# Kernel tuning notes

Measured on AMD Instinct MI355X. Metric: run time of the kernel, lower is better.

## Reference

```python
import math
import jax, jax.numpy as jnp
from jax import lax


D_MODEL = 1024
BATCH = 4
SEQ = 8192
DEPTH = 2

A_HEADS = 4
A_HEAD_DIM = 64
A_V_DIM = 2 * A_HEAD_DIM
A_WIDTH = A_HEADS * A_V_DIM
A_COLS = 3 * A_WIDTH
R_HEAD = 64
R_WIDTH = D_MODEL - A_WIDTH
R_HEADS = R_WIDTH // R_HEAD
N_DIR = 2
DECAY_LORA = 64
ICL_LORA = 64
GATE_LORA = 128
R_COLS = 3 * R_WIDTH + N_DIR * (DECAY_LORA + ICL_LORA) + GATE_LORA
R_SPLITS = (R_WIDTH, 2 * R_WIDTH, 3 * R_WIDTH,
            3 * R_WIDTH + N_DIR * DECAY_LORA,
            3 * R_WIDTH + N_DIR * (DECAY_LORA + ICL_LORA))
IN_COLS = A_COLS + R_COLS
D_FF = 4 * D_MODEL
ROPE_THETA = 10000.0
Q_BLOCK = 128
NORM_EPS = 1e-6
SUBLN_EPS = 1e-5
GN_EPS = 64e-5
N_MOD = 6


def rmsnorm(x, g, eps=NORM_EPS):
    x32 = x.astype(jnp.float32)
    y = x32 * lax.rsqrt(jnp.mean(x32 * x32, axis=-1, keepdims=True) + eps)
    return (y * g.astype(jnp.float32)).astype(x.dtype)


def rope_tables(seq, dim):
    inv = 1.0 / (ROPE_THETA ** (jnp.arange(0, dim, 2, dtype=jnp.float32) / dim))
    ang = jnp.arange(seq, dtype=jnp.float32)[:, None] * inv[None, :]
    return jnp.cos(ang), jnp.sin(ang)


def apply_rope(t, cos, sin):
    t32 = t.astype(jnp.float32)
    half = t.shape[-1] // 2
    t1, t2 = t32[..., :half], t32[..., half:]
    c = cos[None, :, None, None, :]
    s = sin[None, :, None, None, :]
    return jnp.concatenate([t1 * c - t2 * s, t1 * s + t2 * c], axis=-1).astype(t.dtype)


def diff_attention(zq, zk, zv, lam_q1, lam_k1, lam_q2, lam_k2, subln_w, lam_init):
    f32 = jnp.float32
    B, S, _ = zq.shape
    q = zq.reshape(B, S, A_HEADS, 2, A_HEAD_DIM)
    k = zk.reshape(B, S, A_HEADS, 2, A_HEAD_DIM)
    v = zv.reshape(B, S, A_HEADS, A_V_DIM)
    cos, sin = rope_tables(S, A_HEAD_DIM)
    q = apply_rope(q, cos, sin)
    k = apply_rope(k, cos, sin)
    lam = (jnp.exp(jnp.sum(lam_q1.astype(f32) * lam_k1.astype(f32)))
           - jnp.exp(jnp.sum(lam_q2.astype(f32) * lam_k2.astype(f32))) + lam_init)
    n_blocks = S // Q_BLOCK
    qb = q.reshape(B, n_blocks, Q_BLOCK, A_HEADS, 2, A_HEAD_DIM).swapaxes(0, 1)
    scale = A_HEAD_DIM ** -0.5

    def block(q_blk):
        s = jnp.einsum('bqhcd,bkhcd->bhcqk', q_blk, k).astype(f32) * scale
        p = jax.nn.softmax(s, axis=-1)
        w = p[:, :, 0] - lam * p[:, :, 1]
        return jnp.einsum('bhqk,bkhe->bqhe', w.astype(v.dtype), v)

    o = lax.map(block, qb)
    o = o.swapaxes(0, 1).reshape(B, S, A_HEADS, A_V_DIM).astype(f32)
    o = o * lax.rsqrt(jnp.mean(o * o, axis=-1, keepdims=True) + SUBLN_EPS)
    o = o * subln_w.astype(f32) * (1.0 - lam_init)
    return o.reshape(B, S, A_WIDTH).astype(zq.dtype)


def centred_shift_mix(z, mu):
    zp = jnp.pad(z, ((0, 0), (1, 1), (0, 0)))
    nb = 0.5 * (zp[:, :-2] + zp[:, 2:])
    return z + mu.astype(z.dtype) * (nb - z)


def rwkv7_step(state, inp):
    r_t, w_t, k_t, v_t, kk_t, a_t = inp
    sa = jnp.einsum('dbhvk,dbhk->dbhv', state, kk_t)
    state = (state * w_t[..., None, :]
             - sa[..., :, None] * (kk_t * a_t)[..., None, :]
             + v_t[..., :, None] * k_t[..., None, :])
    y = jnp.einsum('dbhvk,dbhk->dbhv', state, r_t)
    return state, y


def rwkv7_bidirectional(z, mu, w0, w2, a0, a2, g2, k_k, k_a, r_k, lnx_w, lnx_b):
    f32 = jnp.float32
    B, S, _ = z.shape
    z = centred_shift_mix(z, mu)
    r, k, v, zd, za, zg = jnp.split(z.astype(f32), R_SPLITS, axis=-1)
    zd = zd.reshape(B, S, N_DIR, DECAY_LORA)
    za = za.reshape(B, S, N_DIR, ICL_LORA)
    wl = w0.astype(f32) + jnp.einsum('bsdr,drc->bsdc', jnp.tanh(zd), w2.astype(f32))
    wl = -jax.nn.softplus(-wl) - 0.5
    decay = jnp.exp(-jnp.exp(wl))
    a = jax.nn.sigmoid(a0.astype(f32) + jnp.einsum('bsdr,drc->bsdc', za, a2.astype(f32)))
    g = jnp.einsum('bsr,rc->bsc', jax.nn.sigmoid(zg), g2.astype(f32))
    heads = lambda t: t.reshape(t.shape[:-1] + (R_HEADS, R_HEAD))
    kk = heads(k * k_k.astype(f32))
    kk = kk / jnp.maximum(jnp.sqrt(jnp.sum(kk * kk, axis=-1, keepdims=True)), 1e-12)
    kd = k[:, :, None, :] * (1.0 + (a - 1.0) * k_a.astype(f32))
    rh, vh = heads(r), heads(v)
    decay_h, a_h, kd_h = heads(decay), heads(a), heads(kd)

    def dir_shared(t):
        return jnp.stack([t, jnp.flip(t, 1)], 0).transpose(2, 0, 1, 3, 4)

    def dir_own(t):
        return jnp.stack([t[:, :, 0], jnp.flip(t[:, :, 1], 1)], 0).transpose(2, 0, 1, 3, 4)

    xs = (dir_shared(rh), dir_own(decay_h), dir_own(kd_h),
          dir_shared(vh), dir_shared(kk), dir_own(a_h))
    state0 = jnp.zeros((N_DIR, B, R_HEADS, R_HEAD, R_HEAD), f32)
    _, ys = lax.scan(rwkv7_step, state0, xs)
    y = (ys[:, 0] + jnp.flip(ys[:, 1], 0)).transpose(1, 0, 2, 3)
    mean = jnp.mean(y, axis=-1, keepdims=True)
    var = jnp.mean(jnp.square(y - mean), axis=-1, keepdims=True)
    y = ((y - mean) * lax.rsqrt(var + GN_EPS)).reshape(B, S, R_WIDTH)
    y = y * lnx_w.astype(f32) + lnx_b.astype(f32)
    bonus = jnp.sum(rh[:, :, None] * kd_h * r_k.astype(f32), axis=-1, keepdims=True) * vh[:, :, None]
    y = y + jnp.sum(bonus, axis=2).reshape(B, S, R_WIDTH)
    return (y * g).astype(z.dtype)


def setup_inputs(seed: int = 0) -> dict:
    key = jax.random.key(seed)
    ks = iter(jax.random.split(key, 32))
    L, D, f32 = DEPTH, D_MODEL, jnp.float32

    def nrm(shape, scale):
        return jax.random.normal(next(ks), shape, f32) * scale

    x = nrm((BATCH, SEQ, D), 1.0)
    c = nrm((BATCH, D), 1.0)
    w_ada = nrm((L, D, N_MOD * D), 0.5 * D ** -0.5)
    b_ada = nrm((L, N_MOD * D), 0.02)
    norm1 = 1.0 + nrm((L, D), 0.02)
    norm2 = 1.0 + nrm((L, D), 0.02)
    w_in = nrm((L, D, IN_COLS), D ** -0.5)
    w_out = nrm((L, D, D), D ** -0.5)
    lam_q1 = nrm((L, A_HEAD_DIM), 0.1)
    lam_k1 = nrm((L, A_HEAD_DIM), 0.1)
    lam_q2 = nrm((L, A_HEAD_DIM), 0.1)
    lam_k2 = nrm((L, A_HEAD_DIM), 0.1)
    subln_w = 1.0 + nrm((L, A_V_DIM), 0.02)
    tshift_mu = jax.random.uniform(next(ks), (L, R_COLS), f32)
    ramp = (jnp.arange(R_WIDTH, dtype=f32) / (R_WIDTH - 1)) ** 0.9
    decay_w0 = (-6.0 + 5.0 * ramp + 0.5)[None, None, :] + nrm((L, N_DIR, R_WIDTH), 0.3)
    decay_w2 = nrm((L, N_DIR, DECAY_LORA, R_WIDTH), 0.5 * DECAY_LORA ** -0.5)
    icl_a0 = nrm((L, N_DIR, R_WIDTH), 0.3)
    icl_a2 = nrm((L, N_DIR, ICL_LORA, R_WIDTH), ICL_LORA ** -0.5)
    gate_g2 = nrm((L, GATE_LORA, R_WIDTH), GATE_LORA ** -0.5)
    k_k = 0.85 + nrm((L, R_WIDTH), 0.05)
    k_a = 1.0 + nrm((L, R_WIDTH), 0.05)
    r_k = nrm((L, R_HEADS, R_HEAD), 0.1)
    lnx_w = 1.0 + nrm((L, R_WIDTH), 0.02)
    lnx_b = nrm((L, R_WIDTH), 0.02)
    w_up = nrm((L, D, D_FF), D ** -0.5)
    w_down = nrm((L, D_FF, D), D_FF ** -0.5)
    norm_f = 1.0 + nrm((D,), 0.02)
    return {'x': x, 'c': c, 'w_ada': w_ada, 'b_ada': b_ada, 'norm1': norm1, 'norm2': norm2,
            'w_in': w_in, 'w_out': w_out, 'lam_q1': lam_q1, 'lam_k1': lam_k1,
            'lam_q2': lam_q2, 'lam_k2': lam_k2, 'subln_w': subln_w, 'tshift_mu': tshift_mu,
            'decay_w0': decay_w0, 'decay_w2': decay_w2, 'icl_a0': icl_a0, 'icl_a2': icl_a2,
            'gate_g2': gate_g2, 'k_k': k_k, 'k_a': k_a, 'r_k': r_k, 'lnx_w': lnx_w,
            'lnx_b': lnx_b, 'w_up': w_up, 'w_down': w_down, 'norm_f': norm_f}


def reference(x, c, w_ada, b_ada, norm1, norm2, w_in, w_out, lam_q1, lam_k1, lam_q2, lam_k2,
              subln_w, tshift_mu, decay_w0, decay_w2, icl_a0, icl_a2, gate_g2, k_k, k_a, r_k,
              lnx_w, lnx_b, w_up, w_down, norm_f):
    for l in range(DEPTH):
        lam_init = 0.8 - 0.6 * math.exp(-0.3 * l)
        mod = jax.nn.silu(c) @ w_ada[l] + b_ada[l]
        sh1, sc1, gt1, sh2, sc2, gt2 = [m[:, None, :] for m in jnp.split(mod, N_MOD, axis=-1)]
        h = rmsnorm(x, norm1[l]) * (1.0 + sc1) + sh1
        proj = jnp.einsum('bsd,dc->bsc', h, w_in[l])
        zq = proj[..., :A_WIDTH]
        zk = proj[..., A_WIDTH:2 * A_WIDTH]
        zv = proj[..., 2 * A_WIDTH:A_COLS]
        zr = proj[..., A_COLS:]
        att = diff_attention(zq, zk, zv, lam_q1[l], lam_k1[l], lam_q2[l], lam_k2[l],
                             subln_w[l], lam_init)
        rec = rwkv7_bidirectional(zr, tshift_mu[l], decay_w0[l], decay_w2[l], icl_a0[l],
                                  icl_a2[l], gate_g2[l], k_k[l], k_a[l], r_k[l],
                                  lnx_w[l], lnx_b[l])
        mix = jnp.einsum('bsd,de->bse', jnp.concatenate([att, rec], axis=-1), w_out[l])
        x = x + gt1 * mix
        h = rmsnorm(x, norm2[l]) * (1.0 + sc2) + sh2
        u = jnp.square(jax.nn.relu(jnp.einsum('bsd,df->bsf', h, w_up[l])))
        x = x + gt2 * jnp.einsum('bsf,fd->bsd', u, w_down[l])
    return rmsnorm(x, norm_f)
```

## Files before the change

kernel.hip:

```cpp
#include <hip/hip_runtime.h>
#include <hip/hip_bf16.h>
#include <hip/hip_cooperative_groups.h>
#include <cstdio>
#include <cmath>
namespace cg = cooperative_groups;

#define DEVI __device__ __forceinline__
using bf16 = __hip_bfloat16;
typedef short bf16x8 __attribute__((ext_vector_type(8)));
typedef short s16x4 __attribute__((ext_vector_type(4)));
typedef float f32x16 __attribute__((ext_vector_type(16)));
typedef float f32x4 __attribute__((ext_vector_type(4)));
typedef unsigned u32x4 __attribute__((ext_vector_type(4)));
typedef unsigned u32x2 __attribute__((ext_vector_type(2)));
typedef float f32x2 __attribute__((ext_vector_type(2)));

constexpr int NTOK = 32768, SEQ = 8192, DM = 1024, LDP = 3456, DFF = 4096;
constexpr int NTHR = 512;
constexpr size_t MiB = 1024 * 1024;
constexpr size_t OFF_WT_IN = 0;
constexpr size_t OFF_WT_OUT = OFF_WT_IN + (size_t)3456 * 1024 * 2;
constexpr size_t OFF_WT_UP = OFF_WT_OUT + (size_t)1024 * 1024 * 2;
constexpr size_t OFF_WT_DOWN = OFF_WT_UP + (size_t)4096 * 1024 * 2;
constexpr size_t OFF_W2T = OFF_WT_DOWN + (size_t)4096 * 1024 * 2;
constexpr size_t OFF_A2T = OFF_W2T + (size_t)2 * 512 * 64 * 2;
constexpr size_t OFF_G2T = OFF_A2T + (size_t)2 * 512 * 64 * 2;
constexpr size_t OFF_U = 26 * MiB;
constexpr size_t OFF_ZL = OFF_U + 216 * MiB;
constexpr size_t OFF_H = OFF_U + 256 * MiB;
constexpr size_t OFF_OMW = OFF_H + 64 * MiB;
constexpr size_t OFF_A = OFF_OMW + 64 * MiB;
constexpr size_t OFF_G = OFF_A + 64 * MiB;
constexpr size_t OFF_MOD = OFF_G + 32 * MiB;
constexpr size_t OFF_COS = OFF_MOD + 1 * MiB;
constexpr size_t OFF_SIN = OFF_COS + 1 * MiB;
constexpr size_t OFF_BAR = OFF_SIN + 1 * MiB;
constexpr size_t WS_NEED = OFF_BAR + 1 * MiB;
constexpr int LDS_BYTES = 131072;

struct Params {
  const float *x, *c, *w_ada, *b_ada, *norm1, *norm2, *w_in, *w_out, *lam_q1, *lam_k1, *lam_q2, *lam_k2, *subln_w, *tshift_mu,
      *decay_w0, *decay_w2, *icl_a0, *icl_a2, *gate_g2, *k_k, *k_a, *r_k, *lnx_w, *lnx_b, *w_up, *w_down, *norm_f;
  float* out;
  char* ws;
  float inv_freq[32];
};

DEVI void grid_barrier(unsigned* bar, unsigned& target) {
  asm volatile("s_waitcnt vmcnt(0) lgkmcnt(0)" ::: "memory");
  __syncthreads();
  target += gridDim.x;
  if (threadIdx.x == 0) {
    __builtin_amdgcn_fence(__ATOMIC_RELEASE, "agent");
    asm volatile("s_waitcnt vmcnt(0)" ::: "memory");
    __hip_atomic_fetch_add(bar, 1u, __ATOMIC_RELAXED, __HIP_MEMORY_SCOPE_AGENT);
    while (__hip_atomic_load(bar, __ATOMIC_RELAXED, __HIP_MEMORY_SCOPE_AGENT) < target) __builtin_amdgcn_s_sleep(2);
    __builtin_amdgcn_fence(__ATOMIC_ACQUIRE, "agent");
    asm volatile("s_waitcnt vmcnt(0)" ::: "memory");
  }
  __syncthreads();
}
#define GSYNC() grid_barrier(gbar, gtarget)
struct Params;
#define SBAR() __builtin_amdgcn_sched_barrier(0)
#define GAS __attribute__((address_space(1)))
#define LAS __attribute__((address_space(3)))
template <class T> DEVI T* launder(T* q) { unsigned long long u = (unsigned long long)q; asm volatile("" : "+v"(u)); return (T*)(GAS T*)u; }
DEVI char* ws_launder(char* w) { return launder(w); }
#define WSV(p) ws_launder((p).ws)
DEVI int tid_opaque() { int t = threadIdx.x; asm volatile("" : "+v"(t)); return t; }
DEVI int crow(int r, int hi) { return (r & 3) + 8 * (r >> 2) + 4 * hi; }
DEVI unsigned cvtpk(float lo, float hi) {
  unsigned r; asm volatile("v_cvt_pk_bf16_f32 %0, %1, %2" : "=v"(r) : "v"(lo), "v"(hi)); return r;
}
DEVI unsigned short f2bf(float x) { return (unsigned short)(cvtpk(x, 0.f) & 0xffffu); }
DEVI float bf2f(unsigned short u) { return __uint_as_float(((unsigned)u) << 16); }
DEVI float bflo(unsigned u) { return __uint_as_float(u << 16); }
DEVI float bfhi(unsigned u) { return __uint_as_float(u & 0xffff0000u); }
template <int CTRL> DEVI float dppf(float x) {
  return __builtin_bit_cast(float, __builtin_amdgcn_mov_dpp(__builtin_bit_cast(int, x), CTRL, 0xf, 0xf, true));
}
DEVI float red8(float x) { x += dppf<0xB1>(x); x += dppf<0x4E>(x); x += dppf<0x141>(x); return x; }
DEVI float red16(float x) { x = red8(x); x += dppf<0x128>(x); return x; }
DEVI float red64(float x) { x = red16(x); x += __shfl_xor(x, 16); x += __shfl_xor(x, 32); return x; }
DEVI float sigmoidf_(float x) { return 1.f / (1.f + __expf(-x)); }
DEVI void unpack8(u32x4 v, float* f) {
  f[0] = bflo(v[0]); f[1] = bfhi(v[0]); f[2] = bflo(v[1]); f[3] = bfhi(v[1]);
  f[4] = bflo(v[2]); f[5] = bfhi(v[2]); f[6] = bflo(v[3]); f[7] = bfhi(v[3]);
}
DEVI u32x4 pack8(const float* f) {
  u32x4 w = {cvtpk(f[0], f[1]), cvtpk(f[2], f[3]), cvtpk(f[4], f[5]), cvtpk(f[6], f[7])}; return w;
}

DEVI void phase_mod(const Params& p, char* lds) {
  float* sc = (float*)lds;
  float* red = sc + 4096;
  const int tid = tid_opaque(), w = tid >> 6, lane = tid & 63;
  for (int i = tid; i < 4096; i += NTHR) { float v = p.c[i]; sc[i] = v / (1.f + expf(-v)); }
  __syncthreads();
  float* mod = (float*)(WSV(p) + OFF_MOD);
  for (int it = blockIdx.x; it < 192; it += gridDim.x) {
    const int l = it / 96, col = (it % 96) * 64 + lane;
    const float* W = p.w_ada + (size_t)l * 1024 * 6144 + col;
    float a0 = 0, a1 = 0, a2 = 0, a3 = 0;
    for (int k = w * 128; k < w * 128 + 128; ++k) {
      float wv = W[(size_t)k * 6144];
      a0 += sc[k] * wv; a1 += sc[1024 + k] * wv; a2 += sc[2048 + k] * wv; a3 += sc[3072 + k] * wv;
    }
    red[(w * 4 + 0) * 64 + lane] = a0; red[(w * 4 + 1) * 64 + lane] = a1;
    red[(w * 4 + 2) * 64 + lane] = a2; red[(w * 4 + 3) * 64 + lane] = a3;
    __syncthreads();
    if (tid < 256) {
      const int bb = tid >> 6; float s = 0;
      for (int ww = 0; ww < 8; ++ww) s += red[(ww * 4 + bb) * 64 + lane];
      mod[(l * 4 + bb) * 6144 + col] = s + p.b_ada[l * 6144 + col];
    }
    __syncthreads();
  }
}

DEVI void phase_rope(const Params& p) {
  float* cosT = (float*)(WSV(p) + OFF_COS); float* sinT = (float*)(WSV(p) + OFF_SIN);
  for (int idx = blockIdx.x * NTHR + tid_opaque(); idx < SEQ * 32; idx += gridDim.x * NTHR) {
    const int pos = idx >> 5, i = idx & 31;
    const float ang = (float)pos * p.inv_freq[i];
    double q = (double)ang * 0.15915494309189533577; q -= floor(q);
    const float f = (float)q;
    cosT[idx] = __builtin_amdgcn_cosf(f); sinT[idx] = __builtin_amdgcn_sinf(f);
  }
}

DEVI void conv_tile(const float* __restrict__ src, int ldsrc, bf16* __restrict__ dst, int lddst, int k0, int n0, float* tile) {
  const int tid = tid_opaque();
#pragma unroll
  for (int ps = 0; ps < 2; ++ps) {
    const int k = ps * 32 + (tid >> 4), n = (tid & 15) * 4;
    const f32x4 v = *(const f32x4*)&src[(size_t)(k0 + k) * ldsrc + n0 + n];
    tile[k * 65 + n + 0] = v[0]; tile[k * 65 + n + 1] = v[1]; tile[k * 65 + n + 2] = v[2]; tile[k * 65 + n + 3] = v[3];
  }
  __syncthreads();
  {
    const int n = tid >> 3, kc = (tid & 7) * 8; float f[8];
#pragma unroll
    for (int j = 0; j < 8; ++j) f[j] = tile[(kc + j) * 65 + n];
    *(u32x4*)&dst[(size_t)(n0 + n) * lddst + k0 + kc] = pack8(f);
  }
  __syncthreads();
}
DEVI void phase_conv(const Params& p, int l, char* lds) {
  float* tile = (float*)lds;
  for (int it = blockIdx.x; it < 3216; it += gridDim.x) {
    const float* src; bf16* dst; int K, N, t = it;
    char* wsb = launder(p.ws);
    if (t < 864) { src = p.w_in + (size_t)l * 1024 * 3456; dst = (bf16*)(wsb + OFF_WT_IN); K = 1024; N = 3456; }
    else if ((t -= 864) < 256) { src = p.w_out + (size_t)l * 1024 * 1024; dst = (bf16*)(wsb + OFF_WT_OUT); K = 1024; N = 1024; }
    else if ((t -= 256) < 1024) { src = p.w_up + (size_t)l * 1024 * 4096; dst = (bf16*)(wsb + OFF_WT_UP); K = 1024; N = 4096; }
    else if ((t -= 1024) < 1024) { src = p.w_down + (size_t)l * 4096 * 1024; dst = (bf16*)(wsb + OFF_WT_DOWN); K = 4096; N = 1024; }
    else if ((t -= 1024) < 16) { const int d = t >> 3; t &= 7; src = p.decay_w2 + (size_t)(l * 2 + d) * 64 * 512; dst = (bf16*)(wsb + OFF_W2T) + d * 512 * 64; K = 64; N = 512; }
    else if ((t -= 16) < 16) { const int d = t >> 3; t &= 7; src = p.icl_a2 + (size_t)(l * 2 + d) * 64 * 512; dst = (bf16*)(wsb + OFF_A2T) + d * 512 * 64; K = 64; N = 512; }
    else { t -= 16; src = p.gate_g2 + (size_t)l * 128 * 512; dst = (bf16*)(wsb + OFF_G2T); K = 128; N = 512; }
    const int nt = N / 64; const int kt = t / nt, ntile = t % nt;
    conv_tile(src, N, dst, K, kt * 64, ntile * 64, tile);
  }
}

DEVI void phase_norm(const float* __restrict__ xin, const float* __restrict__ g, const float* __restrict__ modl, int shoff, int scoff,
                     bf16* __restrict__ H) {
  const int tid = tid_opaque(), w = tid >> 6, lane = tid & 63;
  for (int row = blockIdx.x * 8 + w; row < NTOK; row += gridDim.x * 8) {
    const int b = row >> 13; f32x4 v[4]; float ss = 0;
#pragma unroll
    for (int j = 0; j < 4; ++j) { v[j] = *(const f32x4*)&xin[(size_t)row * DM + j * 256 + lane * 4]; ss += v[j][0] * v[j][0] + v[j][1] * v[j][1] + v[j][2] * v[j][2] + v[j][3] * v[j][3]; }
    ss = red64(ss);
    const float rstd = rsqrtf(ss * (1.f / 1024.f) + 1e-6f);
#pragma unroll
    for (int j = 0; j < 4; ++j) {
      const int col = j * 256 + lane * 4;
      const f32x4 g4 = *(const f32x4*)&g[col];
      const f32x4 sc4 = *(const f32x4*)&modl[b * 6144 + scoff + col];
      const f32x4 sh4 = *(const f32x4*)&modl[b * 6144 + shoff + col];
      float o[4];
#pragma unroll
      for (int e = 0; e < 4; ++e) o[e] = v[j][e] * rstd * g4[e] * (1.f + sc4[e]) + sh4[e];
      u32x2 pk = {cvtpk(o[0], o[1]), cvtpk(o[2], o[3])};
      *(u32x2*)&H[(size_t)row * DM + col] = pk;
    }
  }
}
DEVI void phase_final_norm(float* __restrict__ x, const float* __restrict__ g) {
  const int tid = tid_opaque(), w = tid >> 6, lane = tid & 63;
  for (int row = blockIdx.x * 8 + w; row < NTOK; row += gridDim.x * 8) {
    f32x4 v[4]; float ss = 0;
#pragma unroll
    for (int j = 0; j < 4; ++j) { v[j] = *(const f32x4*)&x[(size_t)row * DM + j * 256 + lane * 4]; ss += v[j][0] * v[j][0] + v[j][1] * v[j][1] + v[j][2] * v[j][2] + v[j][3] * v[j][3]; }
    ss = red64(ss);
    const float rstd = rsqrtf(ss * (1.f / 1024.f) + 1e-6f);
#pragma unroll
    for (int j = 0; j < 4; ++j) {
      const int col = j * 256 + lane * 4;
      const f32x4 g4 = *(const f32x4*)&g[col];
      f32x4 o = {v[j][0] * rstd * g4[0], v[j][1] * rstd * g4[1], v[j][2] * rstd * g4[2], v[j][3] * rstd * g4[3]};
#ifdef SANITIZE
      for (int e = 0; e < 4; ++e) if (!(fabsf(o[e]) < 1e30f)) o[e] = 0.f;
#endif
      *(f32x4*)&x[(size_t)row * DM + col] = o;
    }
  }
}

typedef float f32x4v __attribute__((ext_vector_type(4)));
template <class Epi>
DEVI void gemm_tile(const bf16* __restrict__ A, int lda, const bf16* __restrict__ Bt, int ldb, int K, int m0, int n0, char* lds, Epi&& epi) {
  const int tid = tid_opaque(), wid = tid >> 6, lane = tid & 63, l15 = lane & 15, q = lane >> 4;
  const int wm = wid >> 1, wn = wid & 1;
  char* As = lds; char* Bs = lds + 65536;
  f32x4v acc[4][8];
#pragma unroll
  for (int i = 0; i < 4; ++i)
#pragma unroll
    for (int j = 0; j < 8; ++j) acc[i][j] = f32x4v{0.f, 0.f, 0.f, 0.f};
  const int lrow = tid >> 3, lch = tid & 7, gch = lch ^ ((lrow >> 1) & 7);
  const bf16* Ag = launder(A) + (size_t)(m0 + lrow) * lda + gch * 8;
  const bf16* Bg = launder(Bt) + (size_t)(n0 + lrow) * ldb + gch * 8;
#define GLDS(buf, k0) do { char* a_ = As + (buf) * 32768 + wid * 1024; char* b_ = Bs + (buf) * 32768 + wid * 1024; \
    _Pragma("unroll") for (int i_ = 0; i_ < 4; ++i_) { \
      __builtin_amdgcn_global_load_lds((const GAS unsigned*)(Ag + (size_t)(64 * i_) * lda + (k0)), (LAS unsigned*)(a_ + i_ * 8192), 16, 0, 0); \
      __builtin_amdgcn_global_load_lds((const GAS unsigned*)(Bg + (size_t)(64 * i_) * ldb + (k0)), (LAS unsigned*)(b_ + i_ * 8192), 16, 0, 0); } } while (0)
  const int KT = K >> 6;
  const int sw = (l15 >> 1) & 7;
  const int aoff = (wm * 64 + l15) * 128, boff = (wn * 128 + l15) * 128;
  GLDS(0, 0); asm volatile("s_waitcnt vmcnt(0)" ::: "memory"); __syncthreads();
#pragma unroll 2
  for (int kt = 0; kt < KT; ++kt) {
    if (kt + 1 < KT) GLDS((kt + 1) & 1, (kt + 1) * 64);
    const char* Ab = As + (kt & 1) * 32768 + aoff; const char* Bb = Bs + (kt & 1) * 32768 + boff;
#pragma unroll
    for (int s2 = 0; s2 < 2; ++s2) {
      const int ch = ((4 * s2 + q) ^ sw) * 16;
      bf16x8 af[4];
#pragma unroll
      for (int i = 0; i < 4; ++i) af[i] = *(const bf16x8*)(Ab + i * 2048 + ch);
#pragma unroll
      for (int jh = 0; jh < 2; ++jh) {
        bf16x8 bfr[4];
#pragma unroll
// ... 32 lines not shown
    pmax = fmaxf(__uint_as_float(rr[0]), __uint_as_float(rr[1])); }
  if (__builtin_expect(__all(pmax - m_reg <= ATT_THR / ATT_SCALE), 1)) { mn = m_reg; alpha = 1.f; }
  else { mn = fmaxf(m_reg, pmax); alpha = __builtin_amdgcn_exp2f((m_reg - mn) * C); m_reg = mn; }
  const float mnC = -mn * C;
#pragma unroll
  for (int r = 0; r < 16; ++r) p0[r] = __builtin_amdgcn_exp2f(fmaf(p0[r], C, mnC));
#pragma unroll
  for (int r = 0; r < 16; ++r) p1[r] = __builtin_amdgcn_exp2f(fmaf(p1[r], C, mnC));
}
DEVI void finishSM(f32x16& p0, f32x16& p1, float alpha, float& l_reg, bf16x8& pa0, bf16x8& pa1, bf16x8& pa2, bf16x8& pa3) {
  float ps = 0;
#pragma unroll
  for (int r = 0; r < 16; ++r) ps += p0[r];
#pragma unroll
  for (int r = 0; r < 16; ++r) ps += p1[r];
  { auto rr = __builtin_amdgcn_permlane32_swap(__float_as_uint(ps), __float_as_uint(ps), false, false);
    ps = __uint_as_float(rr[0]) + __uint_as_float(rr[1]); }
  l_reg = l_reg * alpha + ps;
#define PK4(P, BASE, OUT) do { unsigned a0 = cvtpk(P[BASE + 0], P[BASE + 1]), a1 = cvtpk(P[BASE + 2], P[BASE + 3]);   \
    unsigned b0 = cvtpk(P[BASE + 4], P[BASE + 5]), b1 = cvtpk(P[BASE + 6], P[BASE + 7]);                              \
    auto r0 = __builtin_amdgcn_permlane32_swap(a0, b0, false, false); auto r1 = __builtin_amdgcn_permlane32_swap(a1, b1, false, false); \
    u32x4 w = {r0[0], r1[0], r0[1], r1[1]}; OUT = *reinterpret_cast<bf16x8*>(&w); } while (0)
  PK4(p0, 0, pa0); PK4(p0, 8, pa1); PK4(p1, 0, pa2); PK4(p1, 8, pa3);
#undef PK4
}
DEVI int v_st(int k, int c) { const int kk = (k & ~0xC) | ((k & 4) << 1) | ((k & 8) >> 1); return ((kk >> 3) * 4 + (c >> 5)) * 512 + ((kk & 7) * 32 + (c & 31)) * 2; }
DEVI int v_rd_base(int lane) { return ((lane & 3) << 3) | (((lane >> 2) & 3) << 6) | (((lane >> 4) & 1) << 5) | (((lane >> 5) & 1) << 8); }
constexpr int v_rd_off(int d0, int ks, int half) { return d0 * 512 + ks * 4096 + half * 2048; }
template <int OFF> DEVI s16x4 tr_read(int vb) {
  s16x4 r; asm volatile("ds_read_b64_tr_b16 %0, %1 offset:%2" : "=&v"(r) : "v"(vb), "i"(OFF) : "memory"); return r;
}
template <int D0> DEVI void pv_one(f32x16& od, int vb, bf16x8 pa0, bf16x8 pa1, bf16x8 pa2, bf16x8 pa3) {
  const s16x4 l0 = tr_read<v_rd_off(D0, 0, 0)>(vb), h0 = tr_read<v_rd_off(D0, 0, 1)>(vb), l1 = tr_read<v_rd_off(D0, 1, 0)>(vb), h1 = tr_read<v_rd_off(D0, 1, 1)>(vb);
  const s16x4 l2 = tr_read<v_rd_off(D0, 2, 0)>(vb), h2 = tr_read<v_rd_off(D0, 2, 1)>(vb), l3 = tr_read<v_rd_off(D0, 3, 0)>(vb), h3 = tr_read<v_rd_off(D0, 3, 1)>(vb);
  asm volatile("s_waitcnt lgkmcnt(0)" ::: "memory"); SBAR();
#define PK(L, H) (bf16x8){L[0], L[1], L[2], L[3], H[0], H[1], H[2], H[3]}
  od = __builtin_amdgcn_mfma_f32_32x32x16_bf16(pa0, PK(l0, h0), od, 0, 0, 0);
  od = __builtin_amdgcn_mfma_f32_32x32x16_bf16(pa1, PK(l1, h1), od, 0, 0, 0);
  od = __builtin_amdgcn_mfma_f32_32x32x16_bf16(pa2, PK(l2, h2), od, 0, 0, 0);
  od = __builtin_amdgcn_mfma_f32_32x32x16_bf16(pa3, PK(l3, h3), od, 0, 0, 0);
#undef PK
}
DEVI void pv_d0(f32x16* o, int vb, bf16x8 pa0, bf16x8 pa1, bf16x8 pa2, bf16x8 pa3) {
  pv_one<0>(o[0], vb, pa0, pa1, pa2, pa3); pv_one<1>(o[1], vb, pa0, pa1, pa2, pa3); pv_one<2>(o[2], vb, pa0, pa1, pa2, pa3); pv_one<3>(o[3], vb, pa0, pa1, pa2, pa3);
}

DEVI void attn_item(bf16* __restrict__ PJ, int b, int h, int qb, float lam, float one_m_li, const float* __restrict__ subw, char* lds, bool do_store = true) {
  const int tid = tid_opaque(), wid = tid >> 6, lane = tid & 63, r32 = lane & 31, hi = lane >> 5;
  const int cmp = wid & 1, wq = wid >> 1;
  char* V_lds = lds; char* K_lds = lds + 2 * SHM_V;
  float* wsl = (float*)(lds + 2 * SHM_V + 2 * SHM_K) + wid * 64; float* li_l = wsl; float* al_l = wsl + 32;
  const size_t rowQ = (size_t)b * SEQ + (size_t)qb * 128 + wq * 32;
  const bf16* Kh = PJ + (size_t)b * SEQ * LDP + 512 + h * 128;
  float m1 = -1e30f, l1 = 0; f32x16 o1[4] = {}; bf16x8 qr[4];
  { const bf16* Qw = PJ + (rowQ + r32) * LDP + h * 128 + cmp * 64 + hi * 8;
#pragma unroll
    for (int d0 = 0; d0 < 4; ++d0) qr[d0] = *(const bf16x8*)(Qw + d0 * 16); }
  const int sr = tid >> 4, sc = (tid & 15) * 8, vst0 = v_st(sr, sc), vst1 = v_st(32 + sr, sc);
  const int vb0 = (int)(uintptr_t)V_lds + v_rd_base(lane);
  int kof0[4], kof1[4];
#pragma unroll
  for (int d0 = 0; d0 < 4; ++d0) { const int cb = ((cmp * 4 + d0) * 16 + hi * 8) * 2; kof0[d0] = KSWZ(r32, cb); kof1[d0] = KSWZ(32 + r32, cb); }
  bf16x8 vs0, vs1, ks0, ks1;
  const bf16* kpA = Kh + (size_t)sr * LDP + sc; const bf16* kpB = kpA + (size_t)32 * LDP;
  kpA = launder(kpA); kpB = launder(kpB);
#define SLOAD() do { vs0 = *(const bf16x8*)(kpA + 512); vs1 = *(const bf16x8*)(kpB + 512); ks0 = *(const bf16x8*)(kpA); ks1 = *(const bf16x8*)(kpB); \
    kpA += (size_t)64 * LDP; kpB += (size_t)64 * LDP; } while (0)
#define SWRITE(bb) do { *(bf16x8*)(V_lds + (bb) * SHM_V + vst0) = vs0; *(bf16x8*)(V_lds + (bb) * SHM_V + vst1) = vs1; const int kc = sc * 2; \
    *(bf16x8*)(K_lds + (bb) * SHM_K + KSWZ(sr, kc)) = ks0; *(bf16x8*)(K_lds + (bb) * SHM_K + KSWZ(32 + sr, kc)) = ks1; } while (0)
#define RESC(a, o) do { if (__any((a) < 1.f)) { if (hi == 0) al_l[r32] = (a); asm volatile("s_waitcnt lgkmcnt(0)" ::: "memory"); \
    _Pragma("unroll") for (int d = 0; d < 4; ++d) _Pragma("unroll") for (int r = 0; r < 16; ++r) o[d][r] *= al_l[crow(r, hi)]; } } while (0)
  constexpr int NT = SEQ / 64;
#define QKT(P0, P1, KB) do { P0 = f32x16{}; P1 = f32x16{}; \
    _Pragma("unroll") for (int d0 = 0; d0 < 4; ++d0) { \
      const bf16x8 b0 = *reinterpret_cast<const bf16x8*>((KB) + kof0[d0]); const bf16x8 b1 = *reinterpret_cast<const bf16x8*>((KB) + kof1[d0]); \
      P0 = __builtin_amdgcn_mfma_f32_32x32x16_bf16(b0, qr[d0], P0, 0, 0, 0); P1 = __builtin_amdgcn_mfma_f32_32x32x16_bf16(b1, qr[d0], P1, 0, 0, 0); } } while (0)
#define SWAIT() asm volatile("s_waitcnt vmcnt(0)" ::: "memory")
  f32x16 pA0, pA1, pB0, pB1; float mnA, mnB, alA, alB; bf16x8 pa0, pa1, pa2, pa3;
  SLOAD(); SWAIT(); SWRITE(0); __syncthreads();
  QKT(pA0, pA1, K_lds); partialSM(pA0, pA1, m1, mnA, alA);
  SLOAD(); SWAIT(); SWRITE(1); __syncthreads();
#pragma unroll 1
  for (int j = 1; j + 1 < NT; j += 2) {
    SBAR(); QKT(pB0, pB1, K_lds + SHM_K);
    finishSM(pA0, pA1, alA, l1, pa0, pa1, pa2, pa3); SBAR();
    SLOAD(); SBAR();
    pv_d0(o1, vb0, pa0, pa1, pa2, pa3); partialSM(pB0, pB1, m1, mnB, alB);
    __syncthreads(); SWAIT(); SWRITE(0);
    RESC(alB, o1); __syncthreads();
    SBAR(); QKT(pA0, pA1, K_lds);
    finishSM(pB0, pB1, alB, l1, pa0, pa1, pa2, pa3); SBAR();
    SLOAD(); SBAR();
    pv_d0(o1, vb0 + SHM_V, pa0, pa1, pa2, pa3); partialSM(pA0, pA1, m1, mnA, alA);
    __syncthreads(); SWAIT(); SWRITE(1);
    RESC(alA, o1); __syncthreads();
  }
  SBAR(); QKT(pB0, pB1, K_lds + SHM_K);
  finishSM(pA0, pA1, alA, l1, pa0, pa1, pa2, pa3); SBAR();
  pv_d0(o1, vb0, pa0, pa1, pa2, pa3); partialSM(pB0, pB1, m1, mnB, alB);
  __syncthreads(); RESC(alB, o1);
  finishSM(pB0, pB1, alB, l1, pa0, pa1, pa2, pa3); SBAR();
  pv_d0(o1, vb0 + SHM_V, pa0, pa1, pa2, pa3);
  __syncthreads();
#undef QKT
#undef SWAIT
#undef SLOAD
#undef SWRITE
#undef RESC
  if (hi == 0) li_l[r32] = (cmp ? lam : 1.f) / l1;
  asm volatile("s_waitcnt lgkmcnt(0)" ::: "memory");
#pragma unroll
  for (int r = 0; r < 16; ++r) { const float c1 = li_l[crow(r, hi)];
#pragma unroll
    for (int d = 0; d < 4; ++d) o1[d][r] *= c1; }
  float* X = (float*)lds + wq * 4096 + lane;
  if (cmp == 1) {
#pragma unroll
    for (int d = 0; d < 4; ++d)
#pragma unroll
      for (int r = 0; r < 16; ++r) X[(d * 16 + r) * 64] = o1[d][r];
  }
  __syncthreads();
  if (cmp == 0 && do_store) {
    float sw[4];
#pragma unroll
    for (int d = 0; d < 4; ++d) sw[d] = subw[d * 32 + r32] * one_m_li;
    bf16* Ow = PJ + (rowQ + 4 * hi) * LDP + h * 128 + r32;
#pragma unroll
    for (int r = 0; r < 16; ++r) {
      float s = 0;
#pragma unroll
      for (int d = 0; d < 4; ++d) { const float v = o1[d][r] - X[(d * 16 + r) * 64]; o1[d][r] = v; s += v * v; }
      s = red16(s); s += __shfl_xor(s, 16);
      const float rs = rsqrtf(s * (1.f / 128.f) + 1e-5f);
      bf16* orp = launder(Ow + (size_t)((r & 3) + 8 * (r >> 2)) * LDP);
#pragma unroll
      for (int d = 0; d < 4; ++d) *(unsigned short*)&orp[d * 32] = f2bf(o1[d][r] * rs * sw[d]);
    }
  }
  __syncthreads();
}

DEVI void shiftmix8(const bf16* __restrict__ PJ, size_t R, int pos, int col, const float* __restrict__ mu, float* z) {
  float zc[8], zp[8], zn[8];
  unpack8(*(const u32x4*)&PJ[R * LDP + col], zc);
  if (pos > 0) unpack8(*(const u32x4*)&PJ[(R - 1) * LDP + col], zp); else { for (int j = 0; j < 8; ++j) zp[j] = 0.f; }
  if (pos < SEQ - 1) unpack8(*(const u32x4*)&PJ[(R + 1) * LDP + col], zn); else { for (int j = 0; j < 8; ++j) zn[j] = 0.f; }
#pragma unroll
  for (int j = 0; j < 8; ++j) z[j] = zc[j] + mu[j] * (0.5f * (zp[j] + zn[j]) - zc[j]);
}
DEVI void phase_zl(const Params& p, int l) {
  const bf16* PJ = (const bf16*)(WSV(p) + OFF_U); bf16* ZL = (bf16*)(WSV(p) + OFF_ZL);
  const float* mu = p.tshift_mu + (size_t)l * 1920 + 1536;
  for (int idx = blockIdx.x * NTHR + tid_opaque(); idx < NTOK * 48; idx += gridDim.x * NTHR) {
    const int R = idx / 48, ch = idx % 48, j0 = ch * 8, pos = R & (SEQ - 1);
    float m8[8], z[8];
#pragma unroll
    for (int j = 0; j < 8; ++j) m8[j] = mu[j0 + j];
    shiftmix8(PJ, R, pos, 3072 + j0, m8, z);
    if (j0 < 128) { for (int j = 0; j < 8; ++j) z[j] = tanhf(z[j]); }
    else if (j0 >= 256) { for (int j = 0; j < 8; ++j) z[j] = sigmoidf_(z[j]); }
    *(u32x4*)&ZL[(size_t)R * 384 + j0] = pack8(z);
  }
}

DEVI void phase_mix(const Params& p, int l) {
  bf16* PJm = (bf16*)(WSV(p) + OFF_U); bf16* VV = (bf16*)(WSV(p) + OFF_ZL);
  const float* mu = p.tshift_mu + (size_t)l * 1920;
  for (int idx = blockIdx.x * NTHR + tid_opaque(); idx < NTOK * 192; idx += gridDim.x * NTHR) {
    const int R = idx / 192, col = (idx % 192) * 8, pos = R & (SEQ - 1);
    float m8[8], z[8];
#pragma unroll
    for (int j = 0; j < 8; ++j) m8[j] = mu[col + j];
    shiftmix8(PJm, R, pos, 1536 + col, m8, z);
    if (col < 1024) *(u32x4*)&PJm[(size_t)R * LDP + 512 + col] = pack8(z);
    else *(u32x4*)&VV[(size_t)R * 512 + (col - 1024)] = pack8(z);
  }
}

constexpr int SC_T = 16;
constexpr int SC_DIR = 5 * SC_T * 64 + SC_T * 8;
constexpr int SC_BUF = 2 * SC_DIR;
constexpr int SC_SY = 2 * SC_BUF;
struct ScRaw { u32x2 c0, c1, c2, au, om; };
// ... 241 lines not shown
    if (l > 0) phase_conv(p, l, lds);
    phase_norm(xin, p.norm1 + l * DM, modl, 0, 1024, H);
#ifdef REP_EW
    phase_norm(xin, p.norm1 + l * DM, modl, 0, 1024, H);
#endif
    GSYNC();
#ifdef REP_G1
    for (int rep = 0; rep < 2; ++rep)
#endif
    for (int rnd = 0;; ++rnd) {
      int mt, nt; if (!tile_map(rnd, bid, nb, 128, 14, 16, 2, mt, nt)) break;
      gemm_tile(H, DM, WT_IN, DM, DM, mt * 256, nt * 256, lds,
        [&](EPI_ARGS) {
          if (nw >= LDP) return;
          bf16* dst = PJ + (size_t)m * LDP + nw + 4 * q;
          if (nw < 1024) {
            const int pos = m & (SEQ - 1);
            const float* ct = cosT + pos * 32 + 4 * q; const float* st = sinT + pos * 32 + 4 * q;
#define ROPE(T1, T2, IDX, OFF) do { const f32x4 cs = *(const f32x4*)(ct + (IDX)), sn = *(const f32x4*)(st + (IDX)); \
              *(u32x2*)(dst + (OFF)) = pk4(T1[0] * cs[0] - T2[0] * sn[0], T1[1] * cs[1] - T2[1] * sn[1], T1[2] * cs[2] - T2[2] * sn[2], T1[3] * cs[3] - T2[3] * sn[3]); \
              *(u32x2*)(dst + (OFF) + 32) = pk4(T1[0] * sn[0] + T2[0] * cs[0], T1[1] * sn[1] + T2[1] * cs[1], T1[2] * sn[2] + T2[2] * cs[2], T1[3] * sn[3] + T2[3] * cs[3]); } while (0)
            ROPE(c0, c2, 0, 0); ROPE(c1, c3, 16, 16); ROPE(c4, c6, 0, 64); ROPE(c5, c7, 16, 80);
#undef ROPE
          } else {
#define PLAIN(C, J) *(u32x2*)(dst + 16 * (J)) = pk4(C[0], C[1], C[2], C[3])
            EPI_TILES(PLAIN);
#undef PLAIN
          }
        });
    }
    GSYNC();
    phase_zl(p, l);
#ifdef REP_EW
    phase_zl(p, l);
#endif
    {
      float s1 = 0, s2 = 0;
      for (int i = 0; i < 64; ++i) { s1 += p.lam_q1[l * 64 + i] * p.lam_k1[l * 64 + i]; s2 += p.lam_q2[l * 64 + i] * p.lam_k2[l * 64 + i]; }
      const float lam_init = 0.8f - 0.6f * expf(-0.3f * (float)l);
      const float lam = expf(s1) - expf(s2) + lam_init;
#ifndef SKIP_ATT
#ifdef REP_ATT
      for (int rep = 0; rep < 2; ++rep) {
      const bool dst_ = rep == 1;
#else
      { const bool dst_ = true;
#endif
      if (nb == 256) {
        const int xcd = bid & 7, jj = bid >> 3;
#pragma unroll 1
        for (int i4 = 0; i4 < 4; ++i4) {
          {
            const int bh = xcd + 8 * (i4 >> 1), qb = jj + 32 * (i4 & 1);
            attn_item(PJ, bh >> 2, bh & 3, qb, lam, 1.f - lam_init, p.subln_w + l * 128, lds, dst_);
          }
        }
      } else {
#pragma unroll 1
        for (int it = bid; it < 1024; it += nb) attn_item(PJ, it >> 8, (it >> 6) & 3, it & 63, lam, 1.f - lam_init, p.subln_w + l * 128, lds, dst_);
      }
      }
#endif
    }
    GSYNC();
#ifdef REP_LORA
    for (int rep = 0; rep < 2; ++rep)
#endif
    for (int it = bid; it < 5 * 256; it += nb) {
      const int g = it / 256, t = it % 256, mt = t >> 1, nt = t & 1, d = g & 1;
      const bf16* Ap; const bf16* Bp; int ldb, KK;
      if (g < 2) { Ap = ZL + d * 64; Bp = W2T + d * 512 * 64; ldb = 64; KK = 64; }
      else if (g < 4) { Ap = ZL + 128 + d * 64; Bp = A2T + d * 512 * 64; ldb = 64; KK = 64; }
      else { Ap = ZL + 256; Bp = G2T; ldb = 128; KK = 128; }
      const float* w0 = p.decay_w0 + (size_t)(l * 2 + d) * 512; const float* a0 = p.icl_a0 + (size_t)(l * 2 + d) * 512;
      gemm_tile(Ap, 384, Bp, ldb, KK, mt * 256, nt * 256, lds,
        [&](EPI_ARGS) {
          auto tile_ = [&](const f32x4v c, const int j) {
            const int col = nw + 16 * j + 4 * q;
            float o[4];
            if (g < 2) {
              const f32x4 w0c = *(const f32x4*)&w0[col];
#pragma unroll
              for (int e = 0; e < 4; ++e) {
                const float nx = -(c[e] + w0c[e]);
                const float sp = fmaxf(nx, 0.f) + __logf(1.f + __expf(-fabsf(nx)));
                const float ee = __expf(-sp - 0.5f);
                o[e] = ee < 0.03125f ? ee * (1.f - ee * (0.5f - ee * (1.f / 6.f - ee * (1.f / 24.f)))) : 1.f - __expf(-ee);
              }
              typedef _Float16 h4 __attribute__((ext_vector_type(4)));
              h4 hv = {(_Float16)o[0], (_Float16)o[1], (_Float16)o[2], (_Float16)o[3]};
              *(h4*)&OMW[((size_t)m * 2 + d) * 512 + col] = hv;
            } else if (g < 4) {
              const f32x4 a0c = *(const f32x4*)&a0[col];
#pragma unroll
              for (int e = 0; e < 4; ++e) o[e] = 1.f / (1.f + __expf(-(c[e] + a0c[e])));
              *(u32x2*)&AA[((size_t)m * 2 + d) * 512 + col] = pk4(o[0], o[1], o[2], o[3]);
            } else {
              *(u32x2*)&GG[(size_t)m * 512 + col] = pk4(c[0], c[1], c[2], c[3]);
            }
          };
          EPI_TILES(tile_);
        });
    }
    GSYNC();
    phase_mix(p, l);
#ifdef REP_EW
    phase_mix(p, l);
#endif
    GSYNC();
#ifndef SKIP_SCAN
#ifdef REP_SCAN
    phase_scan<REP_SCAN>(p, l, lds);
#endif
    phase_scan<0>(p, l, lds);
#endif
    GSYNC();
#ifndef SKIP_POST
    phase_post(p, l);
#endif
    GSYNC();
    for (int rnd = 0;; ++rnd) {
      int mt, nt; if (!tile_map(rnd, bid, nb, 128, 4, 8, 4, mt, nt)) break;
      gemm_tile(PJ, LDP, WT_OUT, DM, DM, mt * 256, nt * 256, lds,
        [&](EPI_ARGS) {
          const int b = m >> 13; const float* gt = modl + b * 6144 + 2048 + nw + 4 * q;
          const float* xi = xin + (size_t)m * DM + nw + 4 * q; float* xo = p.out + (size_t)m * DM + nw + 4 * q;
          auto tile_ = [&](const f32x4v c, const int j) {
            const f32x4 x4 = *(const f32x4*)(xi + 16 * j), g4 = *(const f32x4*)(gt + 16 * j);
            f32x4 o = {x4[0] + g4[0] * c[0], x4[1] + g4[1] * c[1], x4[2] + g4[2] * c[2], x4[3] + g4[3] * c[3]};
            *(f32x4*)(xo + 16 * j) = o;
          };
          EPI_TILES(tile_);
        });
    }
    GSYNC();
    phase_norm(p.out, p.norm2 + l * DM, modl, 3072, 4096, H);
#ifdef REP_EW
    phase_norm(p.out, p.norm2 + l * DM, modl, 3072, 4096, H);
#endif
    GSYNC();
#ifdef REP_UP
    for (int rep = 0; rep < 2; ++rep)
#endif
    for (int rnd = 0;; ++rnd) {
      int mt, nt; if (!tile_map(rnd, bid, nb, 128, 16, 4, 8, mt, nt)) break;
      gemm_tile(H, DM, WT_UP, DM, DM, mt * 256, nt * 256, lds,
        [&](EPI_ARGS) {
          bf16* dst = U + (size_t)m * DFF + nw + 4 * q;
          auto tile_ = [&](const f32x4v c, const int j) {
            const float u0 = fmaxf(c[0], 0.f), u1 = fmaxf(c[1], 0.f), u2 = fmaxf(c[2], 0.f), u3 = fmaxf(c[3], 0.f);
            *(u32x2*)(dst + 16 * j) = pk4(u0 * u0, u1 * u1, u2 * u2, u3 * u3);
          };
          EPI_TILES(tile_);
        });
    }
    GSYNC();
    for (int rnd = 0;; ++rnd) {
      int mt, nt; if (!tile_map(rnd, bid, nb, 128, 4, 8, 4, mt, nt)) break;
      gemm_tile(U, DFF, WT_DOWN, DFF, DFF, mt * 256, nt * 256, lds,
        [&](EPI_ARGS) {
          const int b = m >> 13; const float* gt = modl + b * 6144 + 5120 + nw + 4 * q;
          float* xo = p.out + (size_t)m * DM + nw + 4 * q;
          auto tile_ = [&](const f32x4v c, const int j) {
            const f32x4 x4 = *(const f32x4*)(xo + 16 * j), g4 = *(const f32x4*)(gt + 16 * j);
            f32x4 o = {x4[0] + g4[0] * c[0], x4[1] + g4[1] * c[1], x4[2] + g4[2] * c[2], x4[3] + g4[3] * c[3]};
            *(f32x4*)(xo + 16 * j) = o;
          };
          EPI_TILES(tile_);
        });
    }
    GSYNC();
  }
#ifdef REP_BAR
  for (int i = 0; i < 20; ++i) GSYNC();
#endif
  phase_final_norm(p.out, p.norm_f);
}

// ... 25 lines not shown
```

Baseline: 7.434 ms.

## Prefetch conv tiles, batch ada loads, drop attention sched barriers, cheaper sigmoids

The weight-conversion phase now software-pipelines its tiles, loading the next tile's global data before writing the current one through LDS. The adaLN modulation GEMV batches 16 strided weight loads per step so more loads are in flight. The attention inner loop drops several scheduling barriers so the compiler can interleave QK^T, softmax and loads more freely. Sigmoid and the decay softplus/exp chain are rewritten with hardware rcp and the identity exp(-softplus(-x)) = sigmoid(x), trading a little precision for fewer transcendental calls.

Result: no change. 7.453 ms (+0.3%).

```diff
diff --git a/kernel.hip b/kernel.hip
--- a/kernel.hip
+++ b/kernel.hip
@@ -83,7 +83,7 @@
 DEVI float red8(float x) { x += dppf<0xB1>(x); x += dppf<0x4E>(x); x += dppf<0x141>(x); return x; }
 DEVI float red16(float x) { x = red8(x); x += dppf<0x128>(x); return x; }
 DEVI float red64(float x) { x = red16(x); x += __shfl_xor(x, 16); x += __shfl_xor(x, 32); return x; }
-DEVI float sigmoidf_(float x) { return 1.f / (1.f + __expf(-x)); }
+DEVI float sigmoidf_(float x) { return __builtin_amdgcn_rcpf(1.f + __expf(-x)); }
 DEVI void unpack8(u32x4 v, float* f) {
   f[0] = bflo(v[0]); f[1] = bfhi(v[0]); f[2] = bflo(v[1]); f[3] = bfhi(v[1]);
   f[4] = bflo(v[2]); f[5] = bfhi(v[2]); f[6] = bflo(v[3]); f[7] = bfhi(v[3]);
@@ -103,9 +103,13 @@
     const int l = it / 96, col = (it % 96) * 64 + lane;
     const float* W = p.w_ada + (size_t)l * 1024 * 6144 + col;
     float a0 = 0, a1 = 0, a2 = 0, a3 = 0;
-    for (int k = w * 128; k < w * 128 + 128; ++k) {
-      float wv = W[(size_t)k * 6144];
-      a0 += sc[k] * wv; a1 += sc[1024 + k] * wv; a2 += sc[2048 + k] * wv; a3 += sc[3072 + k] * wv;
+#pragma unroll 1
+    for (int kb = w * 128; kb < w * 128 + 128; kb += 16) {
+      float wv[16];
+#pragma unroll
+      for (int j = 0; j < 16; ++j) wv[j] = W[(size_t)(kb + j) * 6144];
+#pragma unroll
+      for (int j = 0; j < 16; ++j) { const int k = kb + j; a0 += sc[k] * wv[j]; a1 += sc[1024 + k] * wv[j]; a2 += sc[2048 + k] * wv[j]; a3 += sc[3072 + k] * wv[j]; }
     }
     red[(w * 4 + 0) * 64 + lane] = a0; red[(w * 4 + 1) * 64 + lane] = a1;
     red[(w * 4 + 2) * 64 + lane] = a2; red[(w * 4 + 3) * 64 + lane] = a3;
@@ -130,37 +134,44 @@
   }
 }
 
-DEVI void conv_tile(const float* __restrict__ src, int ldsrc, bf16* __restrict__ dst, int lddst, int k0, int n0, float* tile) {
-  const int tid = tid_opaque();
-#pragma unroll
-  for (int ps = 0; ps < 2; ++ps) {
-    const int k = ps * 32 + (tid >> 4), n = (tid & 15) * 4;
-    const f32x4 v = *(const f32x4*)&src[(size_t)(k0 + k) * ldsrc + n0 + n];
-    tile[k * 65 + n + 0] = v[0]; tile[k * 65 + n + 1] = v[1]; tile[k * 65 + n + 2] = v[2]; tile[k * 65 + n + 3] = v[3];
-  }
-  __syncthreads();
-  {
-    const int n = tid >> 3, kc = (tid & 7) * 8; float f[8];
-#pragma unroll
-    for (int j = 0; j < 8; ++j) f[j] = tile[(kc + j) * 65 + n];
-    *(u32x4*)&dst[(size_t)(n0 + n) * lddst + k0 + kc] = pack8(f);
-  }
-  __syncthreads();
+struct ConvJob { const float* src; bf16* dst; int ldsrc, lddst, k0, n0; };
+DEVI bool conv_job(const Params& p, int l, int it, ConvJob& j) {
+  if (it >= 3216) return false;
+  const float* src; bf16* dst; int K, N, t = it;
+  char* wsb = launder(p.ws);
+  if (t < 864) { src = p.w_in + (size_t)l * 1024 * 3456; dst = (bf16*)(wsb + OFF_WT_IN); K = 1024; N = 3456; }
+  else if ((t -= 864) < 256) { src = p.w_out + (size_t)l * 1024 * 1024; dst = (bf16*)(wsb + OFF_WT_OUT); K = 1024; N = 1024; }
+  else if ((t -= 256) < 1024) { src = p.w_up + (size_t)l * 1024 * 4096; dst = (bf16*)(wsb + OFF_WT_UP); K = 1024; N = 4096; }
+  else if ((t -= 1024) < 1024) { src = p.w_down + (size_t)l * 4096 * 1024; dst = (bf16*)(wsb + OFF_WT_DOWN); K = 4096; N = 1024; }
+  else if ((t -= 1024) < 16) { const int d = t >> 3; t &= 7; src = p.decay_w2 + (size_t)(l * 2 + d) * 64 * 512; dst = (bf16*)(wsb + OFF_W2T) + d * 512 * 64; K = 64; N = 512; }
+  else if ((t -= 16) < 16) { const int d = t >> 3; t &= 7; src = p.icl_a2 + (size_t)(l * 2 + d) * 64 * 512; dst = (bf16*)(wsb + OFF_A2T) + d * 512 * 64; K = 64; N = 512; }
+  else { t -= 16; src = p.gate_g2 + (size_t)l * 128 * 512; dst = (bf16*)(wsb + OFF_G2T); K = 128; N = 512; }
+  const int nt = N / 64;
+  j.src = src; j.dst = dst; j.ldsrc = N; j.lddst = K; j.k0 = (t / nt) * 64; j.n0 = (t % nt) * 64;
+  return true;
 }
 DEVI void phase_conv(const Params& p, int l, char* lds) {
   float* tile = (float*)lds;
-  for (int it = blockIdx.x; it < 3216; it += gridDim.x) {
-    const float* src; bf16* dst; int K, N, t = it;
-    char* wsb = launder(p.ws);
-    if (t < 864) { src = p.w_in + (size_t)l * 1024 * 3456; dst = (bf16*)(wsb + OFF_WT_IN); K = 1024; N = 3456; }
-    else if ((t -= 864) < 256) { src = p.w_out + (size_t)l * 1024 * 1024; dst = (bf16*)(wsb + OFF_WT_OUT); K = 1024; N = 1024; }
-    else if ((t -= 256) < 1024) { src = p.w_up + (size_t)l * 1024 * 4096; dst = (bf16*)(wsb + OFF_WT_UP); K = 1024; N = 4096; }
-    else if ((t -= 1024) < 1024) { src = p.w_down + (size_t)l * 4096 * 1024; dst = (bf16*)(wsb + OFF_WT_DOWN); K = 4096; N = 1024; }
-    else if ((t -= 1024) < 16) { const int d = t >> 3; t &= 7; src = p.decay_w2 + (size_t)(l * 2 + d) * 64 * 512; dst = (bf16*)(wsb + OFF_W2T) + d * 512 * 64; K = 64; N = 512; }
-    else if ((t -= 16) < 16) { const int d = t >> 3; t &= 7; src = p.icl_a2 + (size_t)(l * 2 + d) * 64 * 512; dst = (bf16*)(wsb + OFF_A2T) + d * 512 * 64; K = 64; N = 512; }
-    else { t -= 16; src = p.gate_g2 + (size_t)l * 128 * 512; dst = (bf16*)(wsb + OFF_G2T); K = 128; N = 512; }
-    const int nt = N / 64; const int kt = t / nt, ntile = t % nt;
-    conv_tile(src, N, dst, K, kt * 64, ntile * 64, tile);
+  const int tid = tid_opaque();
+  const int lk = tid >> 4, ln = (tid & 15) * 4;
+  ConvJob cur, nxt; f32x4 v0, v1, w0 = {0.f, 0.f, 0.f, 0.f}, w1 = {0.f, 0.f, 0.f, 0.f};
+  int it = blockIdx.x;
+  bool have = conv_job(p, l, it, cur);
+  if (have) { v0 = *(const f32x4*)&cur.src[(size_t)(cur.k0 + lk) * cur.ldsrc + cur.n0 + ln]; v1 = *(const f32x4*)&cur.src[(size_t)(cur.k0 + 32 + lk) * cur.ldsrc + cur.n0 + ln]; }
+  while (have) {
+    const bool hn = conv_job(p, l, it + gridDim.x, nxt);
+    if (hn) { w0 = *(const f32x4*)&nxt.src[(size_t)(nxt.k0 + lk) * nxt.ldsrc + nxt.n0 + ln]; w1 = *(const f32x4*)&nxt.src[(size_t)(nxt.k0 + 32 + lk) * nxt.ldsrc + nxt.n0 + ln]; }
+    tile[lk * 65 + ln + 0] = v0[0]; tile[lk * 65 + ln + 1] = v0[1]; tile[lk * 65 + ln + 2] = v0[2]; tile[lk * 65 + ln + 3] = v0[3];
+    tile[(32 + lk) * 65 + ln + 0] = v1[0]; tile[(32 + lk) * 65 + ln + 1] = v1[1]; tile[(32 + lk) * 65 + ln + 2] = v1[2]; tile[(32 + lk) * 65 + ln + 3] = v1[3];
+    __syncthreads();
+    {
+      const int n = tid >> 3, kc = (tid & 7) * 8; float f[8];
+#pragma unroll
+      for (int j = 0; j < 8; ++j) f[j] = tile[(kc + j) * 65 + n];
+      *(u32x4*)&cur.dst[(size_t)(cur.n0 + n) * cur.lddst + cur.k0 + kc] = pack8(f);
+    }
+    __syncthreads();
+    cur = nxt; v0 = w0; v1 = w1; have = hn; it += gridDim.x;
   }
 }
 
@@ -359,24 +370,24 @@
   SLOAD(); SWAIT(); SWRITE(1); __syncthreads();
 #pragma unroll 1
   for (int j = 1; j + 1 < NT; j += 2) {
-    SBAR(); QKT(pB0, pB1, K_lds + SHM_K);
-    finishSM(pA0, pA1, alA, l1, pa0, pa1, pa2, pa3); SBAR();
-    SLOAD(); SBAR();
+    QKT(pB0, pB1, K_lds + SHM_K);
+    finishSM(pA0, pA1, alA, l1, pa0, pa1, pa2, pa3);
+    SLOAD();
     pv_d0(o1, vb0, pa0, pa1, pa2, pa3); partialSM(pB0, pB1, m1, mnB, alB);
     __syncthreads(); SWAIT(); SWRITE(0);
     RESC(alB, o1); __syncthreads();
-    SBAR(); QKT(pA0, pA1, K_lds);
-    finishSM(pB0, pB1, alB, l1, pa0, pa1, pa2, pa3); SBAR();
-    SLOAD(); SBAR();
+    QKT(pA0, pA1, K_lds);
+    finishSM(pB0, pB1, alB, l1, pa0, pa1, pa2, pa3);
+    SLOAD();
     pv_d0(o1, vb0 + SHM_V, pa0, pa1, pa2, pa3); partialSM(pA0, pA1, m1, mnA, alA);
     __syncthreads(); SWAIT(); SWRITE(1);
     RESC(alA, o1); __syncthreads();
   }
-  SBAR(); QKT(pB0, pB1, K_lds + SHM_K);
-  finishSM(pA0, pA1, alA, l1, pa0, pa1, pa2, pa3); SBAR();
+  QKT(pB0, pB1, K_lds + SHM_K);
+  finishSM(pA0, pA1, alA, l1, pa0, pa1, pa2, pa3);
   pv_d0(o1, vb0, pa0, pa1, pa2, pa3); partialSM(pB0, pB1, m1, mnB, alB);
   __syncthreads(); RESC(alB, o1);
-  finishSM(pB0, pB1, alB, l1, pa0, pa1, pa2, pa3); SBAR();
+  finishSM(pB0, pB1, alB, l1, pa0, pa1, pa2, pa3);
   pv_d0(o1, vb0 + SHM_V, pa0, pa1, pa2, pa3);
   __syncthreads();
 #undef QKT
@@ -784,9 +795,7 @@
               const f32x4 w0c = *(const f32x4*)&w0[col];
 #pragma unroll
               for (int e = 0; e < 4; ++e) {
-                const float nx = -(c[e] + w0c[e]);
-                const float sp = fmaxf(nx, 0.f) + __logf(1.f + __expf(-fabsf(nx)));
-                const float ee = __expf(-sp - 0.5f);
+                const float ee = 0.60653065971263342f * __builtin_amdgcn_rcpf(1.f + __expf(-(c[e] + w0c[e])));
                 o[e] = ee < 0.03125f ? ee * (1.f - ee * (0.5f - ee * (1.f / 6.f - ee * (1.f / 24.f)))) : 1.f - __expf(-ee);
               }
               typedef _Float16 h4 __attribute__((ext_vector_type(4)));
@@ -795,7 +804,7 @@
             } else if (g < 4) {
               const f32x4 a0c = *(const f32x4*)&a0[col];
 #pragma unroll
-              for (int e = 0; e < 4; ++e) o[e] = 1.f / (1.f + __expf(-(c[e] + a0c[e])));
+              for (int e = 0; e < 4; ++e) o[e] = __builtin_amdgcn_rcpf(1.f + __expf(-(c[e] + a0c[e])));
               *(u32x2*)&AA[((size_t)m * 2 + d) * 512 + col] = pk4(o[0], o[1], o[2], o[3]);
             } else {
               *(u32x2*)&GG[(size_t)m * 512 + col] = pk4(c[0], c[1], c[2], c[3]);
```
